# Kernel optimization log

Measured on AMD Instinct MI355X. Metric: run time of the kernel, lower is better.

## Reference

```python
import jax, jax.numpy as jnp
from jax import lax
import numpy as np

D_MODEL = 1024
BATCH = 8
SEQ = 4096
DEPTH = 4

GRID_W = 64
CTX_LEN = 256
N_MOD = 6
NORM_EPS = 1e-6
ATT_HEADS = 8
ATT_KV_HEADS = 2
HEAD_DIM = 64
WINDOW = 128
ATT_BLOCK = 128
ROPE_BASE = 10000.0
ROPE_PAIRS = HEAD_DIM // 4
ATT_Q = ATT_HEADS * HEAD_DIM
ATT_KV = ATT_KV_HEADS * HEAD_DIM
MLSTM_HEADS = 4
MLSTM_HEAD_DIM = 64
MLSTM_CHUNK = 64
M_W = MLSTM_HEADS * MLSTM_HEAD_DIM
M_GATES = 4 * MLSTM_HEADS
LRU_WIDTH = 256
LRU_BLOCKS = 4
LRU_BW = LRU_WIDTH // LRU_BLOCKS
LRU_C = 8.0
CONV_WIDTH = 4
CONV_LEFT = CONV_WIDTH // 2
D_IN = ATT_Q + 2 * ATT_KV + 4 * M_W + M_GATES + 2 * LRU_WIDTH
D_MIX = ATT_Q + M_W + LRU_WIDTH
D_FF = -(-8 * D_MODEL // (3 * 256)) * 256


def rms_norm(x, g):
    xf = x.astype(jnp.float32)
    y = xf * lax.rsqrt(jnp.mean(xf * xf, axis=-1, keepdims=True) + NORM_EPS)
    return (y * g.astype(jnp.float32)).astype(x.dtype)


def modulate(h, shift, scale):
    return h * (1 + scale) + shift


def flip_streams(a, n_ctx):
    return jnp.concatenate([a[:, :n_ctx][:, ::-1], a[:, n_ctx:][:, ::-1]], axis=1)


def rotate(x, cos, sin):
    x1, x2 = jnp.split(x, 2, axis=-1)
    cos, sin = cos.astype(x.dtype), sin.astype(x.dtype)
    return jnp.concatenate([x1 * cos - x2 * sin, x2 * cos + x1 * sin], axis=-1)


def rope_axial(x, rope):
    cos_r, sin_r, cos_c, sin_c = rope
    half = HEAD_DIM // 2
    return jnp.concatenate([rotate(x[..., :half], cos_r, sin_r), rotate(x[..., half:], cos_c, sin_c)], axis=-1)


def windowed_gqa(q_l, k_l, v_l, q_c, k_c, v_c, sink, rope, need_ctx):
    B, S, _ = q_l.shape
    n_ctx = k_c.shape[1]
    G = ATT_HEADS // ATT_KV_HEADS
    scale = HEAD_DIM ** -0.5
    f32 = jnp.float32
    q = rope_axial(q_l.reshape(B, S, ATT_HEADS, HEAD_DIM), rope) * scale
    k = rope_axial(k_l.reshape(B, S, ATT_KV_HEADS, HEAD_DIM), rope)
    v = v_l.reshape(B, S, ATT_KV_HEADS, HEAD_DIM)
    kc = k_c.reshape(B, n_ctx, ATT_KV_HEADS, HEAD_DIM)
    vc = v_c.reshape(B, n_ctx, ATT_KV_HEADS, HEAD_DIM)
    nb = S // ATT_BLOCK
    qb = q.reshape(B, nb, ATT_BLOCK, ATT_KV_HEADS, G, HEAD_DIM)

    def band(a):
        ap = jnp.pad(a, ((0, 0), (ATT_BLOCK, ATT_BLOCK), (0, 0), (0, 0)))
        ap = ap.reshape(B, nb + 2, ATT_BLOCK, ATT_KV_HEADS, HEAD_DIM)
        return jnp.concatenate([ap[:, :-2], ap[:, 1:-1], ap[:, 2:]], axis=2)

    kw, vw = band(k), band(v)
    blk = jnp.arange(nb)[:, None, None] * ATT_BLOCK
    qpos = blk + jnp.arange(ATT_BLOCK)[None, :, None]
    kpos = blk - ATT_BLOCK + jnp.arange(3 * ATT_BLOCK)[None, None, :]
    valid = (jnp.abs(qpos - kpos) <= WINDOW) & (kpos >= 0) & (kpos < S)
    s_loc = jnp.einsum('bnqkgd,bnskd->bnkgqs', qb, kw).astype(f32)
    s_loc = jnp.where(valid[None, :, None, None], s_loc, -jnp.inf)
    s_ctx = jnp.einsum('bnqkgd,bckd->bnkgqc', qb, kc).astype(f32)
    sink_h = sink.astype(f32).reshape(ATT_KV_HEADS, G, 1, 1)
    s_sink = jnp.broadcast_to(sink_h, s_loc.shape[:-1] + (1,))
    p = jax.nn.softmax(jnp.concatenate([s_loc, s_ctx, s_sink], axis=-1), axis=-1).astype(v.dtype)
    L = 3 * ATT_BLOCK
    o = (jnp.einsum('bnkgqs,bnskd->bnqkgd', p[..., :L], vw)
         + jnp.einsum('bnkgqc,bckd->bnqkgd', p[..., L:L + n_ctx], vc))
    out_l = o.reshape(B, S, ATT_Q)
    out_c = None
    if need_ctx:
        qc = q_c.reshape(B, n_ctx, ATT_KV_HEADS, G, HEAD_DIM) * scale
        s = jnp.einsum('bqkgd,bckd->bkgqc', qc, kc).astype(f32)
        s = jnp.concatenate([s, jnp.broadcast_to(sink_h, s.shape[:-1] + (1,))], axis=-1)
        pc = jax.nn.softmax(s, axis=-1).astype(vc.dtype)
        out_c = jnp.einsum('bkgqc,bckd->bqkgd', pc[..., :n_ctx], vc).reshape(B, n_ctx, ATT_Q)
    return out_l, out_c


def mlstm_chunkwise(q, k, v, log_i, log_f):
    B, T, H, dh = q.shape
    L = MLSTM_CHUNK
    N = T // L
    to_chunks = lambda a: jnp.moveaxis(a.reshape(B, N, L, H, -1), 3, 1)
    qc, kc, vc = to_chunks(q), to_chunks(k), to_chunks(v)
    li = jnp.moveaxis(log_i.reshape(B, N, L, H), 3, 1)
    lf = jnp.moveaxis(log_f.reshape(B, N, L, H), 3, 1)
    b = jnp.cumsum(lf, axis=-1)
    g = b[..., -1]
    a = g[..., None] - b + li
    m_loc = jnp.max(a, axis=-1)
    w = jnp.exp(a - m_loc[..., None])
    C_loc = jnp.einsum('bhnl,bhnld,bhnle->bhnde', w, kc, vc)
    n_loc = jnp.einsum('bhnl,bhnld->bhnd', w, kc)

    def step(carry, xs):
        C, n, m = carry
        g_j, m_j, C_j, n_j = xs
        m_new = jnp.maximum(g_j + m, m_j)
        f_prev = jnp.exp(g_j + m - m_new)
        f_loc = jnp.exp(m_j - m_new)
        C_new = f_prev[..., None, None] * C + f_loc[..., None, None] * C_j
        n_new = f_prev[..., None] * n + f_loc[..., None] * n_j
        return (C_new, n_new, m_new), (C, n, m)

    init = (jnp.zeros((B, H, dh, dh), q.dtype), jnp.zeros((B, H, dh), q.dtype), jnp.zeros((B, H), q.dtype))
    xs = (jnp.moveaxis(g, 2, 0), jnp.moveaxis(m_loc, 2, 0), jnp.moveaxis(C_loc, 2, 0), jnp.moveaxis(n_loc, 2, 0))
    _, (C0, n0, m0) = lax.scan(step, init, xs)
    C0, n0, m0 = jnp.moveaxis(C0, 0, 2), jnp.moveaxis(n0, 0, 2), jnp.moveaxis(m0, 0, 2)
    tril = jnp.tril(jnp.ones((L, L), dtype=bool))
    d_log = jnp.where(tril, b[..., :, None] - b[..., None, :] + li[..., None, :], -jnp.inf)
    m_inter = b + m0[..., None]
    m_t = jnp.maximum(jnp.max(d_log, axis=-1), m_inter)
    f_inter = jnp.exp(m_inter - m_t)
    s = jnp.einsum('bhntd,bhnsd->bhnts', qc, kc) * jnp.exp(d_log - m_t[..., None])
    num = (f_inter[..., None] * jnp.einsum('bhntd,bhnde->bhnte', qc, C0)
           + jnp.einsum('bhnts,bhnse->bhnte', s, vc))
    den = f_inter * jnp.einsum('bhntd,bhnd->bhnt', qc, n0) + jnp.sum(s, axis=-1)
    h = num / jnp.maximum(jnp.abs(den), jnp.exp(-m_t))[..., None]
    return jnp.moveaxis(h, 1, 3).reshape(B, T, H, dh)


def head_norm(h, g):
    mu = jnp.mean(h, axis=-1, keepdims=True)
    var = jnp.mean(jnp.square(h - mu), axis=-1, keepdims=True)
    y = (h - mu) * lax.rsqrt(var + NORM_EPS)
    return y.reshape(h.shape[0], h.shape[1], -1) * g.astype(jnp.float32)


def mlstm_mixer(q_l, k_l, v_l, o_l, g_l, q_c, k_c, v_c, o_c, g_c, gate_b, norm_g, need_ctx):
    n_ctx = q_c.shape[1]
    f32 = jnp.float32
    heads = lambda a: a.astype(f32).reshape(a.shape[0], a.shape[1], MLSTM_HEADS, MLSTM_HEAD_DIM)
    gates = lambda a: a.astype(f32).reshape(a.shape[0], a.shape[1], 4, MLSTM_HEADS) + gate_b.astype(f32)
    q = jnp.concatenate([heads(q_c), heads(q_l)], axis=1)
    k = jnp.concatenate([heads(k_c), heads(k_l)], axis=1) * (MLSTM_HEAD_DIM ** -0.5)
    v = jnp.concatenate([heads(v_c), heads(v_l)], axis=1)
    gt = jnp.concatenate([gates(g_c), gates(g_l)], axis=1)
    h_f = mlstm_chunkwise(q, k, v, gt[:, :, 0], jax.nn.log_sigmoid(gt[:, :, 1]))
    fl = lambda a: flip_streams(a, n_ctx)
    h_b = fl(mlstm_chunkwise(fl(q), fl(k), fl(v), fl(gt[:, :, 2]), fl(jax.nn.log_sigmoid(gt[:, :, 3]))))
    h = h_f + h_b
    finish = lambda hh, o: (jax.nn.sigmoid(o.astype(f32)) * head_norm(hh, norm_g)).astype(o.dtype)
    out_l = finish(h[:, n_ctx:], o_l)
    out_c = finish(h[:, :n_ctx], o_c) if need_ctx else None
    return out_l, out_c


def dwconv(x, w, b):
    T = x.shape[1]
    xp = jnp.pad(x, ((0, 0), (CONV_LEFT, CONV_WIDTH - 1 - CONV_LEFT), (0, 0)))
    return b + sum(w[j] * xp[:, j:j + T] for j in range(CONV_WIDTH))


def block_diag(x, w):
    B, T, _ = x.shape
    y = jnp.einsum('btni,nij->btnj', x.reshape(B, T, LRU_BLOCKS, LRU_BW), w)
    return y.reshape(B, T, LRU_WIDTH)


def linear_scan(a, u):
    def comb(lhs, rhs):
        al, ul = lhs
        ar, ur = rhs
        return al * ar, ar * ul + ur
    _, h = lax.associative_scan(comb, (a, u), axis=1)
    return h


def rglru_mixer(x_l, y_l, x_c, y_c, conv_w, conv_b, gate_w, gate_b, lam, need_ctx):
    n_ctx = x_c.shape[1]
    f32 = jnp.float32
    cw, cb = conv_w.astype(f32), conv_b.astype(f32)
    seq = jnp.concatenate([dwconv(x_c.astype(f32), cw, cb), dwconv(x_l.astype(f32), cw, cb)], axis=1)
    h = 0.0
    for d in range(2):
        r = jax.nn.sigmoid(block_diag(seq, gate_w[d, 0].astype(f32)) + gate_b[d, 0].astype(f32))
        i = jax.nn.sigmoid(block_diag(seq, gate_w[d, 1].astype(f32)) + gate_b[d, 1].astype(f32))
        log_a = -LRU_C * r * jax.nn.softplus(-lam[d].astype(f32))
        a = jnp.exp(log_a)
        u = jnp.sqrt(-jnp.expm1(2.0 * log_a)) * (i * seq)
        if d == 0:
            h = h + linear_scan(a, u)
        else:
            h = h + flip_streams(linear_scan(flip_streams(a, n_ctx), flip_streams(u, n_ctx)), n_ctx)
    out_l = (h[:, n_ctx:] * jax.nn.gelu(y_l.astype(f32))).astype(x_l.dtype)
    out_c = (h[:, :n_ctx] * jax.nn.gelu(y_c.astype(f32))).astype(x_c.dtype) if need_ctx else None
    return out_l, out_c


def token_mixers(p_l, p_c, rope, sink, m_gate_b, m_norm, conv_w, conv_b, lru_w, lru_b, lru_lam, need_ctx):
    sizes = [ATT_Q, ATT_KV, ATT_KV, M_W, M_W, M_W, M_W, M_GATES, LRU_WIDTH, LRU_WIDTH]
    pts = np.cumsum(sizes)[:-1].tolist()
    aq, ak, av, mq, mk, mv, mo, mg, rx, ry = jnp.split(p_l, pts, axis=-1)
    cq, ck, cv, cmq, cmk, cmv, cmo, cmg, crx, cry = jnp.split(p_c, pts, axis=-1)
    att_l, att_c = windowed_gqa(aq, ak, av, cq, ck, cv, sink, rope, need_ctx)
    mem_l, mem_c = mlstm_mixer(mq, mk, mv, mo, mg, cmq, cmk, cmv, cmo, cmg, m_gate_b, m_norm, need_ctx)
    rec_l, rec_c = rglru_mixer(rx, ry, crx, cry, conv_w, conv_b, lru_w, lru_b, lru_lam, need_ctx)
# ... rest of the reference not shown
```

## Files before the change

### kernel.hip

```cpp
#include <hip/hip_runtime.h>
#include <hip/hip_cooperative_groups.h>
#include <cstdio>
#include <cstdint>
namespace cg = cooperative_groups;
namespace pg8 {
#define PG8_LAS __attribute__((address_space(3)))
typedef unsigned short bf16_t;
typedef short bf16x8 __attribute__((ext_vector_type(8)));
typedef float f32x4 __attribute__((ext_vector_type(4)));
typedef unsigned u32x4 __attribute__((ext_vector_type(4)));
constexpr int BM = 256, BK = 64, HALF = 128, HTB = HALF * BK * 2  , STAGE_BYTES = 8 * HTB, NXCD = 8, WGM = 8;

__host__ __device__ __forceinline__ int lds_byte(int r, int c) { const int st = (r >> 4) * 2 + (c >> 5), rr = r & 15, cc = c & 31, ob = rr * 64 + cc * 2; return st * 1024 + (ob ^ (((ob >> 9) & 1) << 5)); }
__host__ __device__ __forceinline__ void stage_rc(int b, int& R, int& C) { const int st = b / 1024, sb = b % 1024, swz = sb ^ (((sb >> 9) & 1) << 5); R = (st >> 1) * 16 + swz / 64; C = (st & 1) * 32 + (swz % 64) / 2; }
__host__ __device__ __forceinline__ int perm32(int rho) { const int n = rho >> 4, i = rho & 15; return 8 * (i >> 2) + 4 * n + (i & 3); }

struct Unit { int pm, pn; };
struct Gemm { const bf16_t* A; const bf16_t* Bt; int M, N, K; };

struct StaticOrder {
    int nM, nN, nwg, G, c, skipc;
    __host__ __device__ void init(int M, int N, int G_, int c_, int skipc_ = 0) { nM = skipc_ ? (M / BM) / 17 * 16 : M / BM; nN = N / BM; nwg = nM * nN; G = G_; c = c_; skipc = skipc_; }
    __host__ __device__ bool next(int i, Unit& u) const {
        const long L = (long)i * G + c; if (L >= nwg) return false;
// ... 168 lines not shown
using pg8::bf16_t; using pg8::bf16x8; using pg8::f32x4; using pg8::u32x4;
typedef float f32x16 __attribute__((ext_vector_type(16)));
typedef unsigned u32x2 __attribute__((ext_vector_type(2)));
#define DI __device__ __forceinline__
#define LDSFENCE() asm volatile("s_waitcnt lgkmcnt(0)" ::: "memory")
#define MFMA16(a, b, c) __builtin_amdgcn_mfma_f32_16x16x32_bf16((a), (b), (c), 0, 0, 0)
#define MFMA32(a, b, c) __builtin_amdgcn_mfma_f32_32x32x16_bf16((a), (b), (c), 0, 0, 0)

constexpr int DM = 1024, NB = 8, SL = 4096, NC = 256, TT = SL + NC, MR = NB * TT, DEPTH = 4;
constexpr int DIN = 2320, DINP = 2304, DFF = 2816;
constexpr int NCH = TT / 64, NCH32 = TT / 32;
constexpr int C_AQ = 0, C_AK = 512, C_AV = 640, C_MQ = 768, C_MK = 1024, C_MV = 1280, C_MO = 1536, C_RX = 1792, C_RY = 2048;
constexpr int MIX_ATT = 0, MIX_M = 512, MIX_R = 768;
constexpr float EPS = 1e-6f;
constexpr int NTHR = 512;
constexpr int RG = 5;
constexpr int LDS_BYTES = 147456;

constexpr size_t MiB = 1u << 20;
constexpr size_t WS_WIN = 0, WS_WOUT = 18 * MiB, WS_WF1 = 26 * MiB, WS_WF2 = 70 * MiB;
constexpr size_t WS_MOD = 92 * MiB, WS_ROPE = 93 * MiB, WS_LW = 93 * MiB + 512 * 1024, WS_GS = 94 * MiB, WS_MS = 94 * MiB + 256 * 1024, WS_M0 = 94 * MiB + 512 * 1024;
constexpr size_t WS_NLOC = 95 * MiB, WS_N0 = 97 * MiB, WS_LAGG = 99 * MiB, WS_CARRY = 104 * MiB, WS_GATES = 107 * MiB, WS_XC = 110 * MiB, WS_BAR = 119 * MiB;
constexpr size_t WS_ACT = 120 * MiB, WS_Y = 188 * MiB, WS_C0 = WS_Y, WS_CLOC = 256 * MiB, WS_P = 324 * MiB, WS_END = 511 * MiB;

struct Params {
    const float *x, *c, *ctx, *c_ctx, *w_ada, *b_ada, *norm_gain, *w_in, *w_out, *attn_sink, *mgate_b, *mnorm, *conv_w, *conv_b, *lru_w, *lru_b, *lru_lam, *w_f1, *w_f2;
    float* out; unsigned char* ws; int ph_lo, ph_hi;
};

DI float bf2f(unsigned short v) { return __uint_as_float((unsigned)v << 16); }
DI unsigned short f2bf(float f) { unsigned u = __float_as_uint(f); return (unsigned short)((u + 0x7fffu + ((u >> 16) & 1u)) >> 16); }
typedef __bf16 bf16x2_hw __attribute__((ext_vector_type(2)));
typedef float f32x2_hw __attribute__((ext_vector_type(2)));
DI unsigned pk2(float lo, float hi) { const f32x2_hw v = {lo, hi}; const bf16x2_hw b = __builtin_convertvector(v, bf16x2_hw); return __builtin_bit_cast(unsigned, b); }
DI void unpack8(const u32x4& v, float* f) {
    f[0] = __uint_as_float(v.x << 16); f[1] = __uint_as_float(v.x & 0xffff0000u); f[2] = __uint_as_float(v.y << 16); f[3] = __uint_as_float(v.y & 0xffff0000u);
    f[4] = __uint_as_float(v.z << 16); f[5] = __uint_as_float(v.z & 0xffff0000u); f[6] = __uint_as_float(v.w << 16); f[7] = __uint_as_float(v.w & 0xffff0000u);
}
DI u32x4 pack8(const float* f) { u32x4 w; w.x = pk2(f[0], f[1]); w.y = pk2(f[2], f[3]); w.z = pk2(f[4], f[5]); w.w = pk2(f[6], f[7]); return w; }
DI float wsum(float v) {
#pragma unroll
    for (int o = 32; o; o >>= 1) v += __shfl_xor(v, o);
    return v;
}
DI float wmaxf(float v) {
#pragma unroll
    for (int o = 32; o; o >>= 1) v = fmaxf(v, __shfl_xor(v, o));
    return v;
}
DI float frcp(float x) { return __builtin_amdgcn_rcpf(x); }
DI float sigmoidf_(float x) { return frcp(1.f + __expf(-x)); }
DI float logsigmoidf_(float x) { return fminf(x, 0.f) - log1pf(__expf(-fabsf(x))); }
DI float softplusf_(float x) { return fmaxf(x, 0.f) + log1pf(__expf(-fabsf(x))); }
DI float gelu_tanh(float y) { const float z = 0.7978845608028654f * (y + 0.044715f * y * y * y); const float th = 1.f - 2.f * frcp(__expf(2.f * z) + 1.f); return 0.5f * y * (1.f + th); }
DI float neg_expm1(float x) { const float pl = -x * (1.f + x * (0.5f + x * (0.16666667f + x * (0.041666668f + x * 0.008333334f)))); const float ex = 1.f - __expf(x); return x > -0.25f ? pl : ex; }
DI int crow(int reg, int h) { return (reg & 3) + 8 * (reg >> 2) + 4 * h; }

DI void transpose_tile(const float* src, int ldw, int k0, int srccol0, bf16_t* dst, int ldk, int dstrow0, float* tile) {
    int tid_l = threadIdx.x; asm volatile("" : "+v"(tid_l)); const int tid = tid_l;
    __syncthreads();
#pragma unroll
    for (int i = 0; i < 8; ++i) { const int kk = (tid >> 6) + 8 * i, nn = tid & 63; tile[kk * 65 + nn] = __builtin_nontemporal_load(&src[(size_t)(k0 + kk) * ldw + srccol0 + nn]); }
    __syncthreads();
    const int nn = tid >> 3, kg = tid & 7; float f[8];
#pragma unroll
    for (int j = 0; j < 8; ++j) f[j] = tile[(kg * 8 + j) * 65 + nn];
    *(u32x4*)(dst + (size_t)(dstrow0 + nn) * ldk + k0 + kg * 8) = pack8(f);
}

DI void convert_layer(const Params& p, unsigned char* lds, int l, int first, int nblk) {
    unsigned char* ws = p.ws; asm volatile("" : "+s"(ws));
    float* ldsf = (float*)lds;
    bf16_t* WIN = (bf16_t*)(ws + WS_WIN); bf16_t* WOUT = (bf16_t*)(ws + WS_WOUT); bf16_t* WF1 = (bf16_t*)(ws + WS_WF1); bf16_t* WF2 = (bf16_t*)(ws + WS_WF2);
    const int me = (int)blockIdx.x - first; if (me < 0) return;
    for (int it = me; it < 2944; it += nblk) {
        int rem = it;
        if (rem < 576) { const int kt = rem / 36, nt = rem % 36, dr = nt * 64, sc = dr < 1792 ? dr : dr + 16;
            transpose_tile(p.w_in + (size_t)l * 1024 * DIN, DIN, kt * 64, sc, WIN + (size_t)l * DINP * 1024, 1024, dr, ldsf); }
        else if (rem < 832) { rem -= 576; const int kt = rem / 16, nt = rem % 16;
            transpose_tile(p.w_out + (size_t)l * 1024 * 1024, 1024, kt * 64, nt * 64, WOUT + (size_t)l * 1024 * 1024, 1024, nt * 64, ldsf); }
        else if (rem < 2240) { rem -= 832; const int kt = rem / 88, nt = rem % 88, dr = nt * 64, tl = dr / 256, wi = dr % 256, sc = wi < 128 ? tl * 128 + wi : DFF + tl * 128 + wi - 128;
            transpose_tile(p.w_f1 + (size_t)l * 1024 * 2 * DFF, 2 * DFF, kt * 64, sc, WF1 + (size_t)l * 2 * DFF * 1024, 1024, dr, ldsf); }
        else { rem -= 2240; const int kt = rem / 16, nt = rem % 16;
            transpose_tile(p.w_f2 + (size_t)l * DFF * 1024, 1024, kt * 64, nt * 64, WF2 + (size_t)l * 1024 * DFF, DFF, nt * 64, ldsf); }
    }
}

DI void phase_setup(const Params& p, unsigned char* lds) {
    int tid_l = threadIdx.x; asm volatile("" : "+v"(tid_l)); const int tid = tid_l, G = gridDim.x, bid = blockIdx.x;
    unsigned char* ws = p.ws; asm volatile("" : "+s"(ws));
    float* ldsf = (float*)lds;
    {
        float* sl = ldsf;
        float* red = ldsf + 9 * 1024;
        for (int i = tid; i < 9 * 1024; i += NTHR) { const int bb = i >> 10, k = i & 1023; const float v = bb < 8 ? p.c[bb * 1024 + k] : p.c_ctx[k]; sl[i] = v / (1.f + __expf(-v)); }
        __syncthreads();
        float* MOD = (float*)(ws + WS_MOD);
        for (int it = bid; it < 4 * 192; it += G) {
            const int l = it / 192, n0 = (it % 192) * 32, cc = tid & 31, kg = tid >> 5;
            float acc[9];
#pragma unroll
            for (int bb = 0; bb < 9; ++bb) acc[bb] = 0.f;
            const float* wp = p.w_ada + ((size_t)l * 1024 + kg * 64) * 6144 + n0 + cc;
#pragma unroll 1
            for (int k0 = 0; k0 < 64; k0 += 16) { float w[16];
#pragma unroll
                for (int k = 0; k < 16; ++k) w[k] = __builtin_nontemporal_load(&wp[(size_t)(k0 + k) * 6144]);
#pragma unroll
                for (int k = 0; k < 16; ++k)
#pragma unroll
                    for (int bb = 0; bb < 9; ++bb) acc[bb] += sl[bb * 1024 + kg * 64 + k0 + k] * w[k]; }
#pragma unroll
            for (int bb = 0; bb < 9; ++bb) red[(kg * 9 + bb) * 32 + cc] = acc[bb];
            __syncthreads();
            if (tid < 288) { const int bb = tid >> 5; float s = p.b_ada[l * 6144 + n0 + cc];
                for (int q = 0; q < 16; ++q) s += red[(q * 9 + bb) * 32 + cc];
                const int ci = n0 >> 10, col = (n0 & 1023) + cc; const float* ng = p.norm_gain + (size_t)l * 4 * 1024;
                if (ci == 1) s = ng[col] * (1.f + s); else if (ci == 2) s = s * ng[1024 + col]; else if (ci == 4) s = ng[2048 + col] * (1.f + s); else if (ci == 5) s = s * ng[3072 + col];
                MOD[((size_t)l * 9 + bb) * 6144 + n0 + cc] = s; }
            __syncthreads();
        }
    }
    convert_layer(p, lds, 0, 0, G);
    {
        bf16_t* LW = (bf16_t*)(ws + WS_LW);
        for (int m = bid; m < 64; m += G) transpose_tile(p.lru_w + (size_t)m * 4096, 64, 0, 0, LW + (size_t)m * 4096, 64, 0, ldsf);
    }
    if (bid == G - 1) {
        float* ROPE = (float*)(ws + WS_ROPE);
        for (int i = tid; i < 1024; i += NTHR) { const int pos = i >> 4, fi = i & 15; const float fr = exp2f(-(float)fi * (13.287712379549449f / 16.f)); const float ang = (float)pos * fr;
            const float n = rintf(ang * 0.15915494309189535f); float r = fmaf(-n, 6.28125f, ang); r = fmaf(-n, 1.9353071795864769e-3f, r);
            ROPE[2 * i] = cosf(r); ROPE[2 * i + 1] = sinf(r); }
    }
}

DI void phase_rows(const Params& p, unsigned char* lds, int l, int kind, float brs = 1.f) {
    int tid_l = threadIdx.x; asm volatile("" : "+v"(tid_l)); const int tid = tid_l, lane = tid & 63, wave = __builtin_amdgcn_readfirstlane(tid >> 6);
    unsigned char* ws = p.ws; asm volatile("" : "+s"(ws));
    const float* MOD = (const float*)(ws + WS_MOD);
    bf16_t* ACT = (bf16_t*)(ws + WS_ACT); const bf16_t* Y = (const bf16_t*)(ws + WS_Y); float* XC = (float*)(ws + WS_XC); float* GATES = (float*)(ws + WS_GATES);
    float* wgT = (float*)lds;
    const bool src_in = (l == 0 && kind <= 1);
    const bool has_br = !(kind == 0 && l == 0);
    const int lb = (kind == 0) ? l - 1 : l;
    const int gi_br = (kind == 1) ? 1 : 3, mi_br = (kind == 1) ? 2 : 5;
    const int gi_pre = (kind == 0) ? 0 : 2, mi_sh = (kind == 0) ? 0 : 3;
    __syncthreads();
    if (kind == 0) {
        const float* wsrc = p.w_in + (size_t)l * 1024 * DIN + 1792;
        for (int i = tid; i < 16384; i += NTHR) { const int k = i >> 4, j = i & 15; wgT[j * 1028 + k] = wsrc[(size_t)k * DIN + j]; }
        __syncthreads();
    }
    const int wg = blockIdx.x * 8 + wave, nwv = gridDim.x * 8;
#pragma unroll 1
    for (int r0 = wg; r0 < MR; r0 += RG * nwv) {
        int rr_[RG]; bool ok[RG]; size_t xoff[RG]; bool isc[RG]; int bb[RG];
        float xv[RG][4][4]; u32x2 yraw[RG][4];
#pragma unroll
        for (int q = 0; q < RG; ++q) {
            int r = r0 + q * nwv; ok[q] = r < MR; if (!ok[q]) r = r0;
            const int b = r / TT, t = r - b * TT; isc[q] = t < NC; bb[q] = isc[q] ? 8 : b; rr_[q] = r;
            if ((kind == 2 || (kind == 1 && l == DEPTH - 1)) && isc[q]) ok[q] = false;
            xoff[q] = isc[q] ? ((size_t)b * NC + t) * DM : ((size_t)b * SL + (t - NC)) * DM;
            const float* xs = src_in ? (isc[q] ? p.ctx + xoff[q] : p.x + xoff[q]) : (isc[q] ? XC + xoff[q] : p.out + xoff[q]);
#pragma unroll
            for (int i = 0; i < 4; ++i) { const f32x4 v = __builtin_nontemporal_load((const f32x4*)(xs + 4 * lane + 256 * i)); xv[q][i][0] = v.x; xv[q][i][1] = v.y; xv[q][i][2] = v.z; xv[q][i][3] = v.w; }
            if (has_br) { const bf16_t* yr = Y + (size_t)r * DM;
#pragma unroll
                for (int i = 0; i < 4; ++i) yraw[q][i] = __builtin_nontemporal_load((const u32x2*)(yr + 4 * lane + 256 * i)); }
        }
#pragma unroll
        for (int q = 0; q < RG; ++q) {
            const int r = rr_[q];
            if (has_br) {
                float yv[4][4]; float ss = 0.f;
#pragma unroll
                for (int i = 0; i < 4; ++i) { const u32x2 v = yraw[q][i];
                    yv[i][0] = __uint_as_float(v.x << 16); yv[i][1] = __uint_as_float(v.x & 0xffff0000u); yv[i][2] = __uint_as_float(v.y << 16); yv[i][3] = __uint_as_float(v.y & 0xffff0000u);
#pragma unroll
                    for (int c = 0; c < 4; ++c) ss += yv[i][c] * yv[i][c]; }
                ss = wsum(ss); const float rs = brs * rsqrtf(ss * (1.f / 1024.f) + EPS);
                const float* gate = MOD + ((size_t)(lb * 9 + bb[q]) * 6 + mi_br) * 1024;
                float* xd = isc[q] ? XC + xoff[q] : p.out + xoff[q];
#pragma unroll
                for (int i = 0; i < 4; ++i) { const float4 mv = *(const float4*)(gate + 4 * lane + 256 * i);
                    xv[q][i][0] += mv.x * (yv[i][0] * rs); xv[q][i][1] += mv.y * (yv[i][1] * rs); xv[q][i][2] += mv.z * (yv[i][2] * rs); xv[q][i][3] += mv.w * (yv[i][3] * rs);
                    if (ok[q]) __builtin_nontemporal_store((f32x4){xv[q][i][0], xv[q][i][1], xv[q][i][2], xv[q][i][3]}, (f32x4*)(xd + 4 * lane + 256 * i)); }
            }
            if (kind != 2) {
                float ss = 0.f;
#pragma unroll
                for (int i = 0; i < 4; ++i)
#pragma unroll
                    for (int c = 0; c < 4; ++c) ss += xv[q][i][c] * xv[q][i][c];
                ss = wsum(ss); const float rs = rsqrtf(ss * (1.f / 1024.f) + EPS);
                const float* sh = MOD + ((size_t)(l * 9 + bb[q]) * 6 + mi_sh) * 1024; const float* sc = sh + 1024;
                float hv[4][4];
#pragma unroll
                for (int i = 0; i < 4; ++i) { const float4 sv = *(const float4*)(sh + 4 * lane + 256 * i); const float4 cv = *(const float4*)(sc + 4 * lane + 256 * i);
                    hv[i][0] = xv[q][i][0] * rs * cv.x + sv.x; hv[i][1] = xv[q][i][1] * rs * cv.y + sv.y; hv[i][2] = xv[q][i][2] * rs * cv.z + sv.z; hv[i][3] = xv[q][i][3] * rs * cv.w + sv.w;
                    u32x2 o; o.x = pk2(hv[i][0], hv[i][1]); o.y = pk2(hv[i][2], hv[i][3]); if (ok[q]) *(u32x2*)(ACT + (size_t)r * DM + 4 * lane + 256 * i) = o; }
                if (kind == 0) {
#pragma unroll
                    for (int i = 0; i < 4; ++i)
#pragma unroll
                        for (int c = 0; c < 4; ++c) xv[q][i][c] = hv[i][c];
                }
            }
        }
        if (kind == 0) {
#pragma unroll 1
            for (int j0 = 0; j0 < 4; ++j0) {
                float a[RG][4];
#pragma unroll
                for (int q = 0; q < RG; ++q)
#pragma unroll
                    for (int jj = 0; jj < 4; ++jj) a[q][jj] = 0.f;
#pragma unroll
                for (int jj = 0; jj < 4; ++jj)
#pragma unroll
                    for (int i = 0; i < 4; ++i) { const float4 w = *(const float4*)(wgT + (4 * j0 + jj) * 1028 + 4 * lane + 256 * i);
#pragma unroll
                        for (int q = 0; q < RG; ++q) a[q][jj] += xv[q][i][0] * w.x + xv[q][i][1] * w.y + xv[q][i][2] * w.z + xv[q][i][3] * w.w; }
#pragma unroll
                for (int q = 0; q < RG; ++q) {
                    { const bool hi = (lane & 32) != 0;
#pragma unroll
                      for (int i = 0; i < 2; ++i) { const float send = hi ? a[q][i] : a[q][i + 2], keep = hi ? a[q][i + 2] : a[q][i]; a[q][i] = keep + __shfl_xor(send, 32); } }
                    { const bool hi = (lane & 16) != 0; const float send = hi ? a[q][0] : a[q][1], keep = hi ? a[q][1] : a[q][0]; a[q][0] = keep + __shfl_xor(send, 16); }
                    a[q][0] += __shfl_xor(a[q][0], 8); a[q][0] += __shfl_xor(a[q][0], 4); a[q][0] += __shfl_xor(a[q][0], 2); a[q][0] += __shfl_xor(a[q][0], 1);
                    if (ok[q] && (lane & 15) == 0) GATES[(size_t)rr_[q] * 16 + 4 * j0 + (lane >> 4)] = a[q][0];
                }
            }
        }
    }
}

DI void attn_unit(const Params& p, unsigned char* lds, int l, int b, int qb64, int kvh, bool isctx) {
    int tid_l = threadIdx.x; asm volatile("" : "+v"(tid_l)); const int tid = tid_l, lane = tid & 63, wave = __builtin_amdgcn_readfirstlane(tid >> 6);
    const int g = wave >> 1, half = wave & 1, head = kvh * 4 + g, hh = lane >> 5, ql = lane & 31;
    unsigned char* ws = p.ws; asm volatile("" : "+s"(ws));
    const bf16_t* P = (const bf16_t*)(ws + WS_P); bf16_t* MIX = (bf16_t*)(ws + WS_ACT); const float* rope = (const float*)(ws + WS_ROPE);
    bf16_t* Ks = (bf16_t*)lds;
    bf16_t* Vt = (bf16_t*)(lds + 18432);
    const size_t rowb = (size_t)b * TT;
    const int qpos = qb64 * 64 + half * 32 + ql;
    const int tq = (isctx ? 0 : NC) + qpos;
    const int kb0 = qb64 >> 1;
    constexpr float LOG2E = 1.4426950408889634f;
    bf16x8 qf[4];
    {
        const bf16_t* qp = P + (rowb + tq) * DINP + C_AQ + head * 64 + 8 * hh;
        float f[4][8];
#pragma unroll
        for (int kk = 0; kk < 4; ++kk) { const u32x4 raw = __builtin_nontemporal_load((const u32x4*)(qp + 16 * kk)); unpack8(raw, f[kk]); }
        if (!isctx) { const int rr = qpos >> 6, cc = qpos & 63;
#pragma unroll
            for (int j = 0; j < 8; ++j) { const int i = 8 * hh + j; const float2 r1 = *(const float2*)(rope + (rr * 16 + i) * 2), r2 = *(const float2*)(rope + (cc * 16 + i) * 2);
                float x1 = f[0][j], x2 = f[1][j]; f[0][j] = x1 * r1.x - x2 * r1.y; f[1][j] = x2 * r1.x + x1 * r1.y;
                x1 = f[2][j]; x2 = f[3][j]; f[2][j] = x1 * r2.x - x2 * r2.y; f[3][j] = x2 * r2.x + x1 * r2.y; } }
#pragma unroll
        for (int kk = 0; kk < 4; ++kk) {
#pragma unroll
            for (int j = 0; j < 8; ++j) f[kk][j] *= 0.125f * LOG2E;
            qf[kk] = __builtin_bit_cast(bf16x8, pack8(f[kk])); }
    }
    const float sink = p.attn_sink[l * 8 + head] * LOG2E;
    float mrun = sink, lsum = hh == 0 ? 1.f : 0.f;
    f32x16 O[2];
#pragma unroll
    for (int c = 0; c < 2; ++c)
#pragma unroll
        for (int i = 0; i < 16; ++i) O[c][i] = 0.f;

    const int skey = tid >> 2, spart = tid & 3, sc = (spart & 1) + (spart >> 1) * 4;
    u32x4 pra, prb, pv0, pv1;
    int ti = 0;
#define ATT_TILE_ROW(ti_) ((ti_) < 2 ? (ti_) * 128 : NC + (kb0 + (ti_) - 3) * 128)
#define ATT_LOAD(ti_) do { const bf16_t* kp_ = P + (rowb + ATT_TILE_ROW(ti_) + skey) * DINP + C_AK + kvh * 64; pra = *(const u32x4*)(kp_ + 8 * sc); prb = *(const u32x4*)(kp_ + 8 * (sc + 2)); \
        const bf16_t* vp_ = P + (rowb + ATT_TILE_ROW(ti_) + skey) * DINP + C_AV + kvh * 64 + spart * 16; pv0 = *(const u32x4*)vp_; pv1 = *(const u32x4*)(vp_ + 8); } while (0)
    ATT_LOAD(0);
#pragma unroll 1
    while (ti < 5) {
        const bool kctx = ti < 2; const int kb = kb0 + ti - 3; const int kt0 = ATT_TILE_ROW(ti);
        int tn = ti + 1;
        if (isctx) { if (tn >= 2) tn = 5; } else { if (tn == 2 && kb0 == 0) tn = 3; if (tn == 4 && kb0 == 31) tn = 5; }
        __syncthreads();
        {
            u32x4 ra = pra, rb = prb;
            if (!kctx) { float fa[8], fb[8]; unpack8(ra, fa); unpack8(rb, fb); const int pos = kt0 - NC + skey, tp = sc < 2 ? pos >> 6 : pos & 63, ib = 8 * (sc & 1);
#pragma unroll
                for (int j = 0; j < 8; ++j) { const float2 cs = *(const float2*)(rope + (tp * 16 + ib + j) * 2); const float x1 = fa[j], x2 = fb[j]; fa[j] = x1 * cs.x - x2 * cs.y; fb[j] = x2 * cs.x + x1 * cs.y; }
                ra = pack8(fa); rb = pack8(fb); }
            *(u32x4*)(Ks + skey * 72 + 8 * sc) = ra; *(u32x4*)(Ks + skey * 72 + 8 * (sc + 2)) = rb;
            const unsigned vv[8] = {pv0.x, pv0.y, pv0.z, pv0.w, pv1.x, pv1.y, pv1.z, pv1.w};
#pragma unroll
            for (int e = 0; e < 8; ++e) { Vt[(spart * 16 + 2 * e) * 136 + skey] = (bf16_t)(vv[e] & 0xffffu); Vt[(spart * 16 + 2 * e + 1) * 136 + skey] = (bf16_t)(vv[e] >> 16); }
        }
        if (tn < 5) ATT_LOAD(tn);
        __syncthreads();
        const bool domask = (!kctx) && (ti != 3);
        int k2lo = 0, k2hi = 2;
        if (!kctx) { if (ti == 2 && (qb64 & 1)) k2lo = 1; if (ti == 4 && !(qb64 & 1)) k2hi = 1; }
#pragma unroll 1
        for (int k2 = k2lo; k2 < k2hi; ++k2) {
            f32x16 s[2];
#pragma unroll
            for (int ks = 0; ks < 2; ++ks) {
#pragma unroll
                for (int i = 0; i < 16; ++i) s[ks][i] = 0.f;
#pragma unroll
                for (int kk = 0; kk < 4; ++kk) { const bf16x8 ka = *(const bf16x8*)(Ks + (64 * k2 + 32 * ks + ql) * 72 + 16 * kk + 8 * hh); s[ks] = MFMA32(ka, qf[kk], s[ks]); }
            }
            if (domask) {
#pragma unroll
                for (int ks = 0; ks < 2; ++ks)
#pragma unroll
                    for (int i = 0; i < 16; ++i) { const int kpos = kb * 128 + 64 * k2 + 32 * ks + crow(i, hh); const int dd = qpos - kpos; if (dd > 128 || dd < -128) s[ks][i] = -INFINITY; } }
            float tmax = fmaxf(s[0][0], s[1][0]);
#pragma unroll
            for (int i = 1; i < 16; ++i) tmax = fmaxf(tmax, fmaxf(s[0][i], s[1][i]));
            tmax = fmaxf(tmax, __shfl_xor(tmax, 32));
            const float mnew = fmaxf(mrun, tmax), alpha = __builtin_amdgcn_exp2f(mrun - mnew); mrun = mnew;
            float psum = 0.f;
#pragma unroll
            for (int ks = 0; ks < 2; ++ks)
#pragma unroll
                for (int i = 0; i < 16; ++i) { s[ks][i] = __builtin_amdgcn_exp2f(s[ks][i] - mnew); psum += s[ks][i]; }
            lsum = lsum * alpha + psum;
#pragma unroll
            for (int dt = 0; dt < 2; ++dt)
#pragma unroll
                for (int i = 0; i < 16; ++i) O[dt][i] *= alpha;
#pragma unroll
            for (int ks = 0; ks < 2; ++ks)
#pragma unroll
                for (int st = 0; st < 2; ++st) {
                    u32x4 pw; pw.x = pk2(s[ks][8 * st], s[ks][8 * st + 1]); pw.y = pk2(s[ks][8 * st + 2], s[ks][8 * st + 3]); pw.z = pk2(s[ks][8 * st + 4], s[ks][8 * st + 5]); pw.w = pk2(s[ks][8 * st + 6], s[ks][8 * st + 7]);
                    const bf16x8 pb = __builtin_bit_cast(bf16x8, pw);
#pragma unroll
                    for (int dt = 0; dt < 2; ++dt) { const bf16_t* vr = Vt + (32 * dt + ql) * 136 + 64 * k2 + 32 * ks + 16 * st + 4 * hh;
                        const u32x2 a0 = *(const u32x2*)vr, a1 = *(const u32x2*)(vr + 8); u32x4 aw; aw.x = a0.x; aw.y = a0.y; aw.z = a1.x; aw.w = a1.y;
                        O[dt] = MFMA32(__builtin_bit_cast(bf16x8, aw), pb, O[dt]); }
                }
        }
        ti = tn;
    }
#undef ATT_LOAD
#undef ATT_TILE_ROW
    {
        const float ltot = lsum + __shfl_xor(lsum, 32), inv = frcp(ltot);
        bf16_t* op = MIX + (rowb + tq) * DM + MIX_ATT + head * 64;
#pragma unroll
        for (int dt = 0; dt < 2; ++dt)
#pragma unroll
            for (int g4 = 0; g4 < 4; ++g4) { u32x2 o; o.x = pk2(O[dt][4 * g4] * inv, O[dt][4 * g4 + 1] * inv); o.y = pk2(O[dt][4 * g4 + 2] * inv, O[dt][4 * g4 + 3] * inv);
                *(u32x2*)(op + 32 * dt + 8 * g4 + 4 * hh) = o; }
    }
}

DI void stage_rows(const bf16_t* src, bf16_t* dst) {
    int tid_l = threadIdx.x; asm volatile("" : "+v"(tid_l)); const int tid = tid_l;
#pragma unroll
    for (int it = 0; it < 4; ++it) { const int idx = tid + it * NTHR, t = idx >> 5, cg = idx & 31; *(u32x4*)(dst + t * 264 + 8 * cg) = *(const u32x4*)(src + (size_t)t * DINP + 8 * cg); }
}
DI void stage_transposed(const bf16_t* src, bf16_t* dst) {
    int tid_l = threadIdx.x; asm volatile("" : "+v"(tid_l)); const int tid = tid_l;
#pragma unroll
    for (int it = 0; it < 4; ++it) { const int idx = tid + it * NTHR, t = idx & 63, cg = idx >> 6; const u32x4 v = *(const u32x4*)(src + (size_t)t * DINP + 8 * cg);
        const unsigned vv[4] = {v.x, v.y, v.z, v.w};
#pragma unroll
        for (int e = 0; e < 4; ++e) { dst[(8 * cg + 2 * e) * 72 + t] = (bf16_t)(vv[e] & 0xffffu); dst[(8 * cg + 2 * e + 1) * 72 + t] = (bf16_t)(vv[e] >> 16); } }
#pragma unroll
    for (int it = 0; it < 2; ++it) { const int idx = tid + it * NTHR; dst[(256 + (idx >> 6)) * 72 + (idx & 63)] = (bf16_t)0x3F80; }
}
DI float prefix_sum(float v, int lane) {
#pragma unroll
    for (int o = 1; o < 64; o <<= 1) { const float u = __shfl_up(v, o); if (lane >= o) v += u; }
    return v;
}
DI float prefix_max(float v, int lane) {
#pragma unroll
    for (int o = 1; o < 64; o <<= 1) { const float u = __shfl_up(v, o); if (lane >= o) v = fmaxf(v, u); }
    return v;
// ... 570 lines not shown
```

Baseline: 5.764 ms.

## Use contiguous row ranges per wave in phase_rows, cache modulation vectors, prefetch Y

After: 5.665 ms (median of 2 runs). Within noise of the previous version (-1.7%).

```diff
diff --git a/kernel.hip b/kernel.hip
--- a/kernel.hip
+++ b/kernel.hip
@@ -344,38 +344,54 @@
         __syncthreads();
     }
     const int wg = blockIdx.x * 8 + wave, nwv = gridDim.x * 8;
-#pragma unroll 1
-    for (int r0 = wg; r0 < MR; r0 += RG * nwv) {
+    const int rbeg = (int)((long)wg * MR / nwv), rend = (int)((long)(wg + 1) * MR / nwv);
+    int bbc = -1; f32x4 vsh[4], vsc[4], vgt[4];
+#pragma unroll
+    for (int i = 0; i < 4; ++i) { vsh[i] = (f32x4){0.f, 0.f, 0.f, 0.f}; vsc[i] = vsh[i]; vgt[i] = vsh[i]; }
+#pragma unroll 1
+    for (int r0 = rbeg; r0 < rend; r0 += RG) {
         int rr_[RG]; bool ok[RG]; size_t xoff[RG]; bool isc[RG]; int bb[RG];
-        float xv[RG][4][4]; u32x2 yraw[RG][4];
+        float xv[RG][4][4]; u32x2 ycur[4], ynxt[4];
 #pragma unroll
         for (int q = 0; q < RG; ++q) {
-            int r = r0 + q * nwv; ok[q] = r < MR; if (!ok[q]) r = r0;
+            int r = r0 + q; ok[q] = r < rend; if (!ok[q]) r = r0;
             const int b = r / TT, t = r - b * TT; isc[q] = t < NC; bb[q] = isc[q] ? 8 : b; rr_[q] = r;
             if ((kind == 2 || (kind == 1 && l == DEPTH - 1)) && isc[q]) ok[q] = false;
             xoff[q] = isc[q] ? ((size_t)b * NC + t) * DM : ((size_t)b * SL + (t - NC)) * DM;
             const float* xs = src_in ? (isc[q] ? p.ctx + xoff[q] : p.x + xoff[q]) : (isc[q] ? XC + xoff[q] : p.out + xoff[q]);
 #pragma unroll
             for (int i = 0; i < 4; ++i) { const f32x4 v = __builtin_nontemporal_load((const f32x4*)(xs + 4 * lane + 256 * i)); xv[q][i][0] = v.x; xv[q][i][1] = v.y; xv[q][i][2] = v.z; xv[q][i][3] = v.w; }
-            if (has_br) { const bf16_t* yr = Y + (size_t)r * DM;
-#pragma unroll
-                for (int i = 0; i < 4; ++i) yraw[q][i] = __builtin_nontemporal_load((const u32x2*)(yr + 4 * lane + 256 * i)); }
         }
+        if (has_br) { const bf16_t* yr = Y + (size_t)rr_[0] * DM;
+#pragma unroll
+            for (int i = 0; i < 4; ++i) ycur[i] = __builtin_nontemporal_load((const u32x2*)(yr + 4 * lane + 256 * i)); }
 #pragma unroll
         for (int q = 0; q < RG; ++q) {
             const int r = rr_[q];
+            __builtin_amdgcn_sched_barrier(0);
+            if (has_br && q + 1 < RG) { const bf16_t* yr = Y + (size_t)rr_[q + 1] * DM;
+#pragma unroll
+                for (int i = 0; i < 4; ++i) ynxt[i] = __builtin_nontemporal_load((const u32x2*)(yr + 4 * lane + 256 * i)); }
+            if (bb[q] != bbc) {
+                bbc = bb[q];
+                if (has_br) { const float* gate = MOD + ((size_t)(lb * 9 + bbc) * 6 + mi_br) * 1024;
+#pragma unroll
+                    for (int i = 0; i < 4; ++i) vgt[i] = *(const f32x4*)(gate + 4 * lane + 256 * i); }
+                if (kind != 2) { const float* sh = MOD + ((size_t)(l * 9 + bbc) * 6 + mi_sh) * 1024;
+#pragma unroll
+                    for (int i = 0; i < 4; ++i) { vsh[i] = *(const f32x4*)(sh + 4 * lane + 256 * i); vsc[i] = *(const f32x4*)(sh + 1024 + 4 * lane + 256 * i); } }
+            }
             if (has_br) {
                 float yv[4][4]; float ss = 0.f;
 #pragma unroll
-                for (int i = 0; i < 4; ++i) { const u32x2 v = yraw[q][i];
+                for (int i = 0; i < 4; ++i) { const u32x2 v = ycur[i];
                     yv[i][0] = __uint_as_float(v.x << 16); yv[i][1] = __uint_as_float(v.x & 0xffff0000u); yv[i][2] = __uint_as_float(v.y << 16); yv[i][3] = __uint_as_float(v.y & 0xffff0000u);
 #pragma unroll
                     for (int c = 0; c < 4; ++c) ss += yv[i][c] * yv[i][c]; }
                 ss = wsum(ss); const float rs = brs * rsqrtf(ss * (1.f / 1024.f) + EPS);
-                const float* gate = MOD + ((size_t)(lb * 9 + bb[q]) * 6 + mi_br) * 1024;
                 float* xd = isc[q] ? XC + xoff[q] : p.out + xoff[q];
 #pragma unroll
-                for (int i = 0; i < 4; ++i) { const float4 mv = *(const float4*)(gate + 4 * lane + 256 * i);
+                for (int i = 0; i < 4; ++i) { const f32x4 mv = vgt[i];
                     xv[q][i][0] += mv.x * (yv[i][0] * rs); xv[q][i][1] += mv.y * (yv[i][1] * rs); xv[q][i][2] += mv.z * (yv[i][2] * rs); xv[q][i][3] += mv.w * (yv[i][3] * rs);
                     if (ok[q]) __builtin_nontemporal_store((f32x4){xv[q][i][0], xv[q][i][1], xv[q][i][2], xv[q][i][3]}, (f32x4*)(xd + 4 * lane + 256 * i)); }
             }
@@ -386,10 +402,9 @@
 #pragma unroll
                     for (int c = 0; c < 4; ++c) ss += xv[q][i][c] * xv[q][i][c];
                 ss = wsum(ss); const float rs = rsqrtf(ss * (1.f / 1024.f) + EPS);
-                const float* sh = MOD + ((size_t)(l * 9 + bb[q]) * 6 + mi_sh) * 1024; const float* sc = sh + 1024;
                 float hv[4][4];
 #pragma unroll
-                for (int i = 0; i < 4; ++i) { const float4 sv = *(const float4*)(sh + 4 * lane + 256 * i); const float4 cv = *(const float4*)(sc + 4 * lane + 256 * i);
+                for (int i = 0; i < 4; ++i) { const f32x4 sv = vsh[i], cv = vsc[i];
                     hv[i][0] = xv[q][i][0] * rs * cv.x + sv.x; hv[i][1] = xv[q][i][1] * rs * cv.y + sv.y; hv[i][2] = xv[q][i][2] * rs * cv.z + sv.z; hv[i][3] = xv[q][i][3] * rs * cv.w + sv.w;
                     u32x2 o; o.x = pk2(hv[i][0], hv[i][1]); o.y = pk2(hv[i][2], hv[i][3]); if (ok[q]) *(u32x2*)(ACT + (size_t)r * DM + 4 * lane + 256 * i) = o; }
                 if (kind == 0) {
@@ -399,29 +414,27 @@
                         for (int c = 0; c < 4; ++c) xv[q][i][c] = hv[i][c];
                 }
             }
+            if (has_br && q + 1 < RG) {
+#pragma unroll
+                for (int i = 0; i < 4; ++i) ycur[i] = ynxt[i]; }
         }
         if (kind == 0) {
 #pragma unroll 1
-            for (int j0 = 0; j0 < 4; ++j0) {
-                float a[RG][4];
-#pragma unroll
-                for (int q = 0; q < RG; ++q)
-#pragma unroll
-                    for (int jj = 0; jj < 4; ++jj) a[q][jj] = 0.f;
-#pragma unroll
-                for (int jj = 0; jj < 4; ++jj)
-#pragma unroll
-                    for (int i = 0; i < 4; ++i) { const float4 w = *(const float4*)(wgT + (4 * j0 + jj) * 1028 + 4 * lane + 256 * i);
+            for (int j0 = 0; j0 < 8; ++j0) {
+                float a[RG][2];
+#pragma unroll
+                for (int q = 0; q < RG; ++q) { a[q][0] = 0.f; a[q][1] = 0.f; }
+#pragma unroll
+                for (int jj = 0; jj < 2; ++jj)
+#pragma unroll
+                    for (int i = 0; i < 4; ++i) { const float4 w = *(const float4*)(wgT + (2 * j0 + jj) * 1028 + 4 * lane + 256 * i);
 #pragma unroll
                         for (int q = 0; q < RG; ++q) a[q][jj] += xv[q][i][0] * w.x + xv[q][i][1] * w.y + xv[q][i][2] * w.z + xv[q][i][3] * w.w; }
 #pragma unroll
                 for (int q = 0; q < RG; ++q) {
-                    { const bool hi = (lane & 32) != 0;
-#pragma unroll
-                      for (int i = 0; i < 2; ++i) { const float send = hi ? a[q][i] : a[q][i + 2], keep = hi ? a[q][i + 2] : a[q][i]; a[q][i] = keep + __shfl_xor(send, 32); } }
-                    { const bool hi = (lane & 16) != 0; const float send = hi ? a[q][0] : a[q][1], keep = hi ? a[q][1] : a[q][0]; a[q][0] = keep + __shfl_xor(send, 16); }
-                    a[q][0] += __shfl_xor(a[q][0], 8); a[q][0] += __shfl_xor(a[q][0], 4); a[q][0] += __shfl_xor(a[q][0], 2); a[q][0] += __shfl_xor(a[q][0], 1);
-                    if (ok[q] && (lane & 15) == 0) GATES[(size_t)rr_[q] * 16 + 4 * j0 + (lane >> 4)] = a[q][0];
+                    { const bool hi = (lane & 32) != 0; const float send = hi ? a[q][0] : a[q][1], keep = hi ? a[q][1] : a[q][0]; a[q][0] = keep + __shfl_xor(send, 32); }
+                    a[q][0] += __shfl_xor(a[q][0], 16); a[q][0] += __shfl_xor(a[q][0], 8); a[q][0] += __shfl_xor(a[q][0], 4); a[q][0] += __shfl_xor(a[q][0], 2); a[q][0] += __shfl_xor(a[q][0], 1);
+                    if (ok[q] && (lane & 31) == 0) GATES[(size_t)rr_[q] * 16 + 2 * j0 + (lane >> 5)] = a[q][0];
                 }
             }
         }
```
